# Performance work log

Hardware: AMD Instinct MI355X
Metric: run time of the kernel (lower is better)

Reference implementation:

```python
import math
import jax, jax.numpy as jnp
from jax import lax

D_MODEL = 1024
BATCH = 16
SEQ = 256
DEPTH = 2
DEC_BATCH = 4
DEC_SEQ = 2048
PAST_LEN = 256

GRID_W = 64
HEAD_DIM = 64
GQA_Q_HEADS = 8
GQA_KV_HEADS = 2
MLA_HEADS = 8
MLA_Q_RANK = 384
MLA_KV_RANK = 256
MLA_NOPE = 64
MLA_ROPE = 32
MLA_V = 64
HY_CH = 512
HY_ORDER = 2
HY_BANDS = 8
HY_EMB = 1 + 2 * HY_BANDS
HY_FFN = 64
HY_TARGET = 1e-2
HY_FAST_DECAY_PCT = 0.3
HY_SLOW_DECAY_PCT = 1.5
N_BRANCH = 3
BRANCH_W = 512
FFN_DIM = 2816
ROPE_THETA = 10000.0
Q_BLOCK = 128
EPS = 1e-6
MOD_CHUNKS = 6
SPLIT_SIZES = (GQA_Q_HEADS * HEAD_DIM, GQA_KV_HEADS * HEAD_DIM, GQA_KV_HEADS * HEAD_DIM,
               MLA_Q_RANK, MLA_KV_RANK, MLA_ROPE, 3 * HY_CH, N_BRANCH * D_MODEL)
IN_COLS = sum(SPLIT_SIZES)


def _split_points():
    pts, acc = [], 0
    for s in SPLIT_SIZES[:-1]:
        acc += s
        pts.append(acc)
    return pts


def rms_norm(x, g):
    xf = x.astype(jnp.float32)
    y = xf * lax.rsqrt(jnp.mean(xf * xf, axis=-1, keepdims=True) + EPS)
    return (y * g.astype(jnp.float32)).astype(x.dtype)


def grid_rope(L, rot_dim):
    rows = L // GRID_W
    row = jnp.repeat(jnp.arange(rows, dtype=jnp.float32), GRID_W)
    col = jnp.tile(jnp.arange(GRID_W, dtype=jnp.float32), rows)
    axis_dim = rot_dim // 2
    inv = ROPE_THETA ** (-jnp.arange(0, axis_dim, 2, dtype=jnp.float32) / axis_dim)
    ang = jnp.concatenate([row[:, None] * inv, col[:, None] * inv], axis=-1)
    return jnp.cos(ang), jnp.sin(ang)


def apply_rope(x, rope):
    cos, sin = rope
    shp = x.shape
    xr = x.astype(jnp.float32).reshape(shp[:-1] + (shp[-1] // 2, 2))
    x0, x1 = xr[..., 0], xr[..., 1]
    c = cos[:, None, :]
    s = sin[:, None, :]
    out = jnp.stack([x0 * c - x1 * s, x0 * s + x1 * c], axis=-1).reshape(shp)
    return out.astype(x.dtype)


def blocked_attention(q, k, v, scale):
    B, Lq, H, Dk = q.shape
    Hkv = k.shape[2]
    G = H // Hkv
    Dv = v.shape[-1]
    nb = Lq // Q_BLOCK
    qb = jnp.moveaxis(q.reshape(B, nb, Q_BLOCK, Hkv, G, Dk), 1, 0)

    def one_block(qblk):
        s = jnp.einsum("bqhgd,bkhd->bhgqk", qblk, k, preferred_element_type=jnp.float32) * scale
        p = jax.nn.softmax(s, axis=-1).astype(v.dtype)
        return jnp.einsum("bhgqk,bkhd->bqhgd", p, v)

    o = lax.map(one_block, qb)
    return jnp.moveaxis(o, 0, 1).reshape(B, Lq, H, Dv)


def dwconv3(x, w, b):
    xp = jnp.pad(x, ((0, 0), (1, 1), (0, 0)))
    return xp[:, :-2] * w[0] + xp[:, 1:-1] * w[1] + xp[:, 2:] * w[2] + b


def hyena_filters(L, w1, b1, w2, b2, w3, freq):
    f32 = jnp.float32
    t = jnp.arange(L, dtype=f32)
    tn = t / max(L - 1, 1)
    bands = jnp.linspace(1e-4, HY_BANDS - 1, HY_BANDS, dtype=f32)
    ang = (2.0 * math.pi / L) * t[:, None] * bands[None, :]
    z = jnp.concatenate([tn[:, None], jnp.cos(ang), -jnp.sin(ang)], axis=-1)
    freq = freq.astype(f32)
    h = jnp.sin(freq[0] * (z @ w1.astype(f32) + b1.astype(f32)))
    h = jnp.sin(freq[1] * (h @ w2.astype(f32) + b2.astype(f32)))
    h = (h @ w3.astype(f32)).reshape(L, 2, HY_ORDER, HY_CH)
    min_decay = math.log(HY_TARGET) / HY_FAST_DECAY_PCT
    max_decay = math.log(HY_TARGET) / HY_SLOW_DECAY_PCT
    deltas = jnp.abs(jnp.linspace(min_decay, max_decay, HY_CH, dtype=f32))
    window = jnp.exp(-tn[:, None] * deltas[None, :])
    h = h * window[:, None, None, :]
    fwd = h[:, 0]
    bwd = h[1:, 1]
    l1 = jnp.sum(jnp.abs(fwd), axis=0) + jnp.sum(jnp.abs(bwd), axis=0) + EPS
    fwd = fwd / l1
    bwd = bwd / l1
    kern = jnp.concatenate([fwd, jnp.zeros((1, HY_ORDER, HY_CH), f32), bwd[::-1]], axis=0)
    return jnp.fft.rfft(kern, axis=0)


def long_conv(u, kf):
    L = u.shape[1]
    uf = jnp.fft.rfft(u.astype(jnp.float32), n=2 * L, axis=1)
    return jnp.fft.irfft(uf * kf[None], n=2 * L, axis=1)[:, :L].astype(u.dtype)


def hyena_branch(hy_in, lp):
    L = hy_in.shape[1]
    u = dwconv3(hy_in, lp["hy_short_w"], lp["hy_short_b"])
    v, x1, x2 = jnp.split(u, 3, axis=-1)
    kf = hyena_filters(L, lp["hy_w1"], lp["hy_b1"], lp["hy_w2"], lp["hy_b2"], lp["hy_w3"], lp["hy_freq"])
    z = v
    for n, gate in enumerate((x1, x2)):
        z = gate * (long_conv(z, kf[:, n]) + lp["hy_bias"][n] * z)
    return z


def token_mixers(h, lp, ctx_cache, rope_a, rope_b):
    B, L, _ = h.shape
    proj = h @ lp["w_in"]
    q_a, k_a, v_a, cq, ckv, kpe, hy_in, gates = jnp.split(proj, _split_points(), axis=-1)
    q_a = rms_norm(q_a.reshape(B, L, GQA_Q_HEADS, HEAD_DIM), lp["gqa_q_norm"])
    k_a = rms_norm(k_a.reshape(B, L, GQA_KV_HEADS, HEAD_DIM), lp["gqa_k_norm"])
    v_a = v_a.reshape(B, L, GQA_KV_HEADS, HEAD_DIM)
    cq = rms_norm(cq, lp["mla_q_norm"])
    q_b = (cq @ lp["mla_w_uq"]).reshape(B, L, MLA_HEADS, MLA_NOPE + MLA_ROPE)
    q_nope, q_pe = q_b[..., :MLA_NOPE], q_b[..., MLA_NOPE:]
    ckv = rms_norm(ckv, lp["mla_kv_norm"])
    kpe = kpe[:, :, None, :]
    if ctx_cache is None:
        new_ctx = (k_a, v_a, ckv, kpe[:, :, 0])
        keys_a, vals_a, ckv_all, kpe_all = k_a, v_a, ckv, kpe
    else:
        new_ctx = None
        q_a = apply_rope(q_a, rope_a)
        q_pe = apply_rope(q_pe, rope_b)
        c_k, c_v, c_ckv, c_kpe = ctx_cache
        keys_a = jnp.concatenate([c_k, apply_rope(k_a, rope_a)], axis=1)
        vals_a = jnp.concatenate([c_v, v_a], axis=1)
        ckv_all = jnp.concatenate([c_ckv, ckv], axis=1)
        kpe_all = jnp.concatenate([c_kpe[:, :, None, :], apply_rope(kpe, rope_b)], axis=1)
    o_a = blocked_attention(q_a, keys_a, vals_a, HEAD_DIM ** -0.5).reshape(B, L, BRANCH_W)
    kv = (ckv_all @ lp["mla_w_ukv"]).reshape(B, -1, MLA_HEADS, MLA_NOPE + MLA_V)
    k_b = jnp.concatenate([kv[..., :MLA_NOPE], jnp.broadcast_to(kpe_all, kv.shape[:-1] + (MLA_ROPE,))], axis=-1)
    q_b = jnp.concatenate([q_nope, q_pe], axis=-1)
    o_b = blocked_attention(q_b, k_b, kv[..., MLA_NOPE:], (MLA_NOPE + MLA_ROPE) ** -0.5).reshape(B, L, BRANCH_W)
    o_c = hyena_branch(hy_in, lp)
    branches = jnp.einsum("nblc,ncd->nbld", jnp.stack([o_a, o_b, o_c]), lp["w_branch"])
    g = jax.nn.sigmoid(gates.reshape(B, L, N_BRANCH, D_MODEL))
    merged = jnp.einsum("blnd,nbld->bld", g, branches)
    return merged @ lp["w_out"], new_ctx


def conv_ffn(h, lp):
    u = dwconv3(h @ lp["ffn_up"], lp["ffn_conv_w"], lp["ffn_conv_b"])
    a, g = jnp.split(u, 2, axis=-1)
    return (jax.nn.silu(g) * a) @ lp["ffn_down"]


def trunk_layer(x, cond, lp, ctx_cache, rope_a, rope_b):
    mod = (jax.nn.silu(cond) @ lp["w_mod"] + lp["b_mod"])[:, None, :]
    sh1, sc1, g1, sh2, sc2, g2 = jnp.split(mod, MOD_CHUNKS, axis=-1)
    h = rms_norm(x, lp["norm1"]) * (1 + sc1) + sh1
    o, new_ctx = token_mixers(h, lp, ctx_cache, rope_a, rope_b)
    x = x + g1 * o
    h = rms_norm(x, lp["norm2"]) * (1 + sc2) + sh2
    x = x + g2 * conv_ffn(h, lp)
    return x, new_ctx


def setup_inputs(seed: int = 0) -> dict:
    key = jax.random.key(seed)
    keys = iter(jax.random.split(key, 48))
    f32 = jnp.float32
    D = D_MODEL

    def nrm(shape, scale):
        return jax.random.normal(next(keys), shape, f32) * scale

    def gain(shape):
        return 1.0 + nrm(shape, 0.05)

    return {
        "x_prompt": nrm((BATCH, SEQ, D), 1.0),
        "x_sample": nrm((DEC_BATCH, DEC_SEQ, D), 1.0),
        "cache_gqa_k": nrm((DEC_BATCH, DEPTH, PAST_LEN, GQA_KV_HEADS, HEAD_DIM), 1.0),
        "cache_gqa_v": nrm((DEC_BATCH, DEPTH, PAST_LEN, GQA_KV_HEADS, HEAD_DIM), 1.0),
        "cache_mla_ckv": nrm((DEC_BATCH, DEPTH, PAST_LEN, MLA_KV_RANK), 1.0),
        "cache_mla_kpe": nrm((DEC_BATCH, DEPTH, PAST_LEN, MLA_ROPE), 1.0),
        "c": nrm((DEC_BATCH, D), 1.0),
        "c_ctx": nrm((D,), 1.0),
        "w_mod": nrm((DEPTH, D, MOD_CHUNKS * D), 0.5 * D ** -0.5),
        "b_mod": nrm((DEPTH, MOD_CHUNKS * D), 0.01),
        "norm1": gain((DEPTH, D)),
        "norm2": gain((DEPTH, D)),
        "w_in": nrm((DEPTH, D, IN_COLS), D ** -0.5),
        "gqa_q_norm": gain((DEPTH, HEAD_DIM)),
        "gqa_k_norm": gain((DEPTH, HEAD_DIM)),
        "mla_q_norm": gain((DEPTH, MLA_Q_RANK)),
        "mla_kv_norm": gain((DEPTH, MLA_KV_RANK)),
        "mla_w_uq": nrm((DEPTH, MLA_Q_RANK, MLA_HEADS * (MLA_NOPE + MLA_ROPE)), MLA_Q_RANK ** -0.5),
        "mla_w_ukv": nrm((DEPTH, MLA_KV_RANK, MLA_HEADS * (MLA_NOPE + MLA_V)), MLA_KV_RANK ** -0.5),
        "hy_short_w": nrm((DEPTH, 3, 3 * HY_CH), 3 ** -0.5),
        "hy_short_b": nrm((DEPTH, 3 * HY_CH), 0.02),
        "hy_w1": nrm((DEPTH, HY_EMB, HY_FFN), HY_EMB ** -0.5),
        "hy_b1": nrm((DEPTH, HY_FFN), 0.1),
        "hy_w2": nrm((DEPTH, HY_FFN, HY_FFN), HY_FFN ** -0.5),
        "hy_b2": nrm((DEPTH, HY_FFN), 0.1),
        "hy_w3": nrm((DEPTH, HY_FFN, 2 * HY_ORDER * HY_CH), HY_FFN ** -0.5),
        "hy_freq": gain((DEPTH, 2, HY_FFN)),
        "hy_bias": nrm((DEPTH, HY_ORDER, HY_CH), 0.5),
        "w_branch": nrm((DEPTH, N_BRANCH, BRANCH_W, D), BRANCH_W ** -0.5),
        "w_out": nrm((DEPTH, D, D), D ** -0.5),
        "ffn_up": nrm((DEPTH, D, 2 * FFN_DIM), D ** -0.5),
        "ffn_conv_w": nrm((DEPTH, 3, 2 * FFN_DIM), 3 ** -0.5),
        "ffn_conv_b": nrm((DEPTH, 2 * FFN_DIM), 0.02),
        "ffn_down": nrm((DEPTH, FFN_DIM, D), FFN_DIM ** -0.5),
        "final_norm": gain((D,)),
    }


def reference(x_prompt, x_sample, cache_gqa_k, cache_gqa_v, cache_mla_ckv, cache_mla_kpe, c, c_ctx,
              w_mod, b_mod, norm1, norm2, w_in, gqa_q_norm, gqa_k_norm, mla_q_norm, mla_kv_norm,
              mla_w_uq, mla_w_ukv, hy_short_w, hy_short_b, hy_w1, hy_b1, hy_w2, hy_b2, hy_w3, hy_freq,
              hy_bias, w_branch, w_out, ffn_up, ffn_conv_w, ffn_conv_b, ffn_down, final_norm):
    L_lat = x_sample.shape[1]
    rope_a = grid_rope(L_lat, HEAD_DIM)
    rope_b = grid_rope(L_lat, MLA_ROPE)
    xp = x_prompt
# ... rest of the reference not shown
```

## Files before the change

kernel.hip:

```cpp
#include <hip/hip_runtime.h>
#include <hip/hip_cooperative_groups.h>
#include <cstdio>
#include <cstdint>
namespace cg = cooperative_groups;
namespace pg8 {
#define PG8_LAS __attribute__((address_space(3)))
typedef unsigned short bf16_t;
typedef short bf16x8 __attribute__((ext_vector_type(8)));
typedef float f32x4 __attribute__((ext_vector_type(4)));
typedef unsigned u32x4 __attribute__((ext_vector_type(4)));
constexpr int BM = 256, BK = 64, HALF = 128, HTB = HALF * BK * 2  , STAGE_BYTES = 8 * HTB, NXCD = 8, WGM = 8;

__host__ __device__ __forceinline__ int lds_byte(int r, int c) { const int st = (r >> 4) * 2 + (c >> 5), rr = r & 15, cc = c & 31, ob = rr * 64 + cc * 2; return st * 1024 + (ob ^ (((ob >> 9) & 1) << 5)); }
__host__ __device__ __forceinline__ void stage_rc(int b, int& R, int& C) { const int st = b / 1024, sb = b % 1024, swz = sb ^ (((sb >> 9) & 1) << 5); R = (st >> 1) * 16 + swz / 64; C = (st & 1) * 32 + (swz % 64) / 2; }
__host__ __device__ __forceinline__ int perm32(int rho) { const int n = rho >> 4, i = rho & 15; return 8 * (i >> 2) + 4 * n + (i & 3); }

struct Unit { int pm, pn, gi; };
struct Gemm { const bf16_t* A; const bf16_t* Bt; int M, N, K, lda, ldb; size_t gsA, gsB; };

struct StaticOrder {
    int nM, nN, nwg, G, c;
    __host__ __device__ void init(int M, int N, int G_, int c_) { nM = M / BM; nN = N / BM; nwg = nM * nN; G = G_; c = c_; }
    __host__ __device__ bool next(int i, Unit& u) const {
        const long L = (long)i * G + c; if (L >= nwg) return false;
// ... 74 lines not shown
            *(GAS u32x4*)(base + (size_t)(row0 + ai * HALF + m * 16) * 1024 + col0 + bj * HALF) = w; }
    }
};
struct EpiMerge {
    static constexpr bool PERM = true, AFTER_DRAIN = false;
    const bf16_t* S0; bf16_t* M;
    __device__ __forceinline__ void operator()(const f32x4 (&acc)[2][2][4][2], const Unit& u, int wr, int wc, int fr, int fq) const {
        const int row0 = u.pm * BM + wr * 64 + fr, col0 = u.pn * BM + wc * 32 + 8 * fq;
        const int MODE = u.gi; const bf16_t* S = (const bf16_t*)((const unsigned char*)S0 - (size_t)((u.gi + 1) >> 1) * (121u << 20) + (size_t)(u.gi >> 1) * (24u << 20));
        EPI_FOR { const size_t off = (size_t)(row0 + ai * HALF + m * 16) * 1024 + col0 + bj * HALF;
            const u32x4 sw = *(const GAS u32x4*)(S + off);
            f32x4 s0 = (f32x4){__uint_as_float(sw.x << 16), __uint_as_float(sw.x & 0xffff0000u), __uint_as_float(sw.y << 16), __uint_as_float(sw.y & 0xffff0000u)};
            f32x4 s1 = (f32x4){__uint_as_float(sw.z << 16), __uint_as_float(sw.z & 0xffff0000u), __uint_as_float(sw.w << 16), __uint_as_float(sw.w & 0xffff0000u)};
            f32x4 v0 = acc[ai][bj][m][0] * s0, v1 = acc[ai][bj][m][1] * s1;
            if (MODE >= 1) { const u32x4 mw = *(const GAS u32x4*)(M + off);
                v0 = v0 + (f32x4){__uint_as_float(mw.x << 16), __uint_as_float(mw.x & 0xffff0000u), __uint_as_float(mw.y << 16), __uint_as_float(mw.y & 0xffff0000u)};
                v1 = v1 + (f32x4){__uint_as_float(mw.z << 16), __uint_as_float(mw.z & 0xffff0000u), __uint_as_float(mw.w << 16), __uint_as_float(mw.w & 0xffff0000u)}; }
            u32x4 w; w.x = cvt_pk_bf16(v0[0], v0[1]); w.y = cvt_pk_bf16(v0[2], v0[3]); w.z = cvt_pk_bf16(v1[0], v1[1]); w.w = cvt_pk_bf16(v1[2], v1[3]); *(GAS u32x4*)(M + off) = w; }
    }
};
struct EpiResid {
    static constexpr bool PERM = true, AFTER_DRAIN = false;
    float* X; const float* gate;
    __device__ __forceinline__ void operator()(const f32x4 (&acc)[2][2][4][2], const Unit& u, int wr, int wc, int fr, int fq) const {
        const int row0 = u.pm * BM + wr * 64 + fr, col0 = u.pn * BM + wc * 32 + 8 * fq;
        const int mrow = (u.pm < 16) ? 0 : 1 + ((u.pm - 16) >> 3);
        const float* gp = gate + (size_t)mrow * 6144 + col0;
        f32x4 g[2][2];
#pragma unroll
        for (int bj = 0; bj < 2; ++bj) { g[bj][0] = *(const GAS f32x4*)(gp + bj * HALF); g[bj][1] = *(const GAS f32x4*)(gp + bj * HALF + 4); }
        EPI_FOR { float* xp = X + (size_t)(row0 + ai * HALF + m * 16) * 1024 + col0 + bj * HALF;
            const f32x4 x0 = *(const GAS f32x4*)xp, x1 = *(const GAS f32x4*)(xp + 4);
            *(GAS f32x4*)xp = x0 + g[bj][0] * acc[ai][bj][m][0]; *(GAS f32x4*)(xp + 4) = x1 + g[bj][1] * acc[ai][bj][m][1]; }
    }
};

template <class Epi, class Sched, bool ALIGN_EPI = false, bool SP2 = false>
__device__ __forceinline__ void gemm_phase(PG8_LAS unsigned char* lds, const Gemm g, const Sched& S, const Epi& E) {
    int tid_l = threadIdx.x; asm volatile("" : "+v"(tid_l));
    const int tid = tid_l, wid = __builtin_amdgcn_readfirstlane(tid >> 6), lane = tid & 63, wr = wid >> 2, wc = wid & 3, fr = lane & 15, fq = lane >> 4;
    const int K = g.K, nt = K / BK;
    unsigned voffA[2], voffB[2];
#pragma unroll
    for (int i = 0; i < 2; ++i) { int R, C; stage_rc(tid * 16 + i * 8192, R, C); const int Rb = Epi::PERM ? ((R & ~31) + perm32(R & 31)) : R;
        voffA[i] = (unsigned)(R * g.lda + C) * 2u; voffB[i] = (unsigned)(Rb * g.ldb + C) * 2u; }
    const size_t kstep = (size_t)(BK * 2);
    const size_t hstepA = (size_t)HALF * g.lda * 2, hstepB = (size_t)HALF * g.ldb * 2;
    const size_t tstepA = 2 * hstepA, tstepB = 2 * hstepB;
    const unsigned ldsw = (unsigned)wid * 1024u;
    const int aoff = lds_byte(wr * 64 + fr, fq * 8), boff = lds_byte(wc * 32 + fr, fq * 8);
#define PG8_SA(b, h) (((b) * 2 + (h)) * HTB)
#define PG8_SB(b, h) ((4 + (b) * 2 + (h)) * HTB)
#define PG8_STAGE(bufoff, gbase, voff) do { _Pragma("unroll") for (int _i = 0; _i < 2; ++_i) \
        __builtin_amdgcn_global_load_lds((const unsigned*)((const char*)(gbase) + (voff)[_i]), (PG8_LAS unsigned*)(lds + (bufoff) + ldsw + _i * 8192), 16, 0, 0); } while (0)
#define PG8_LDA(dst, b, h) do { _Pragma("unroll") for (int m = 0; m < 4; ++m) _Pragma("unroll") for (int k = 0; k < 2; ++k) dst[m][k] = *(const PG8_LAS bf16x8*)(lds + PG8_SA(b, h) + aoff + m * 2048 + k * 1024); } while (0)
#define PG8_LDB(dst, b, h) do { _Pragma("unroll") for (int n = 0; n < 2; ++n) _Pragma("unroll") for (int k = 0; k < 2; ++k) dst[n][k] = *(const PG8_LAS bf16x8*)(lds + PG8_SB(b, h) + boff + n * 2048 + k * 1024); } while (0)
#define PG8_MMA(ai, bj, At, Bt) do { __builtin_amdgcn_s_setprio(1); _Pragma("unroll") for (int m = 0; m < 4; ++m) _Pragma("unroll") for (int n = 0; n < 2; ++n) _Pragma("unroll") for (int k = 0; k < 2; ++k) \
        acc[ai][bj][m][n] = __builtin_amdgcn_mfma_f32_16x16x32_bf16(Bt[n][k], At[m][k], acc[ai][bj][m][n], 0, 0, 0); __builtin_amdgcn_s_setprio(0); } while (0)
#define PG8_WAIT_V(n) asm volatile("s_waitcnt vmcnt(" #n ")" ::: "memory")
#define PG8_WAIT_L(n) asm volatile("s_waitcnt lgkmcnt(" #n ")" ::: "memory")
#define PG8_BAR __builtin_amdgcn_s_barrier()
#define PG8_SCHED __builtin_amdgcn_sched_barrier(0)
    Unit cur, nxt; int ui = 0;
    if (!S.next(0, cur)) return;
    f32x4 acc[2][2][4][2];
#pragma unroll
// ... 62 lines not shown
        if (!has_next) break;
#pragma unroll
        for (int a = 0; a < 2; ++a)
#pragma unroll
            for (int b = 0; b < 2; ++b)
#pragma unroll
                for (int m = 0; m < 4; ++m)
#pragma unroll
                    for (int n = 0; n < 2; ++n) acc[a][b][m][n] = (f32x4){0.f, 0.f, 0.f, 0.f};
        cur = nxt; cA = nA; cB = nB; ++ui;
        if constexpr (ALIGN_EPI) { if (wr == 1) PG8_BAR; }
    }
    PG8_WAIT_V(0);
    if constexpr (!ALIGN_EPI) { if (wr == 0) PG8_BAR; }
    PG8_BAR;
    if constexpr (Epi::AFTER_DRAIN) { E.fused(acc, cur, wr, wc, fr, fq, lds, wid, lane); S.done(cur); }
#undef PG8_SA
#undef PG8_SB
#undef PG8_STAGE
#undef PG8_LDA
#undef PG8_LDB
#undef PG8_MMA
#undef PG8_WAIT_V
#undef PG8_WAIT_L
#undef PG8_BAR
#undef PG8_SCHED
}
}

constexpr int TCTX = 4096, TLAT = 8192, TT = 12288, DM = 1024, NKEYROWS = 13312;
constexpr float EPSN = 1e-6f;
constexpr size_t MiB = 1u << 20;
constexpr size_t WS_MOD = 0, MOD_BYTES = 2 * 5 * 6144 * 4, WS_BAR = 262144, BAR_REGION = 16384, ZERO_BYTES = WS_BAR + 5 * BAR_REGION;
constexpr size_t WS_HID = 1 * MiB;
constexpr size_t WS_WIN = 3 * MiB  , WS_WG = 11 * MiB  , WS_WUQ = 15 * MiB, WS_WKN = 16 * MiB, WS_WVV = 16 * MiB + 262144, WS_WB = 17 * MiB, WS_WO = 20 * MiB, WS_WUP = 22 * MiB, WS_WDN = 33 * MiB;
constexpr size_t WS_U = 39 * MiB, WS_ACT = 171 * MiB, WS_HBF = 171 * MiB  , WS_HBF1 = 165 * MiB  ;
constexpr size_t WS_QA = 39 * MiB, WS_KVR = 51 * MiB, WS_CQ = 57 * MiB, WS_CKVR = 69 * MiB, WS_HYR = 75 * MiB, WS_OA = 75 * MiB, WS_OB = 87 * MiB, WS_OC = 99 * MiB;
constexpr size_t WS_UT = 111 * MiB, WS_QB = 147 * MiB, WS_CKVALL = 189 * MiB, WS_KPEALL = 196 * MiB, WS_KNB = 197 * MiB, WS_VTB = 210 * MiB, WS_KA = 223 * MiB, WS_VTA = 227 * MiB;
constexpr size_t WS_S0 = 232 * MiB  , WS_S1 = 111 * MiB, WS_S2 = 135 * MiB, WS_MBF = 195 * MiB, WS_END = 256 * MiB;
constexpr int KA_LAT = 16 * 2 * 256 * 64;
constexpr int UT_LAT = 16 * 1536 * 256;
constexpr int OUT_K = 12582912, OUT_V = 13631488, OUT_CKV = 14680064, OUT_KPE = 16777216;
constexpr int LDS_BYTES = 147456;
constexpr int NPHASE = 24;

#ifndef GAS
#define GAS __attribute__((address_space(1)))
#endif
#define LAS __attribute__((address_space(3)))
typedef unsigned short bf16;
typedef unsigned v4u __attribute__((ext_vector_type(4)));
typedef unsigned v2u __attribute__((ext_vector_type(2)));
typedef float f32x4 __attribute__((ext_vector_type(4)));
typedef float f32x16 __attribute__((ext_vector_type(16)));
typedef short bf16x8 __attribute__((ext_vector_type(8)));
typedef short bf16x4 __attribute__((ext_vector_type(4)));
#define LDS_WAIT() asm volatile("s_waitcnt lgkmcnt(0)" ::: "memory")
__device__ __forceinline__ unsigned f2bf(float f) { unsigned u = __builtin_bit_cast(unsigned, f); return (u + 0x7fffu + ((u >> 16) & 1u)) >> 16; }
__device__ __forceinline__ unsigned pk2(float lo, float hi) { return f2bf(lo) | (f2bf(hi) << 16); }
__device__ __forceinline__ float bflo(unsigned w) { return __uint_as_float(w << 16); }
__device__ __forceinline__ float bfhi(unsigned w) { return __uint_as_float(w & 0xffff0000u); }
__device__ __forceinline__ float bf1(bf16 b) { return __uint_as_float(((unsigned)b) << 16); }
__device__ __forceinline__ void fsincos(float x, float& s, float& c) { float rev = x * 0.15915494309189535f; rev = rev - rintf(rev); s = __builtin_amdgcn_sinf(rev); c = __builtin_amdgcn_cosf(rev); }
__device__ __forceinline__ float fsin(float x) { float rev = x * 0.15915494309189535f; rev = rev - rintf(rev); return __builtin_amdgcn_sinf(rev); }
__device__ __forceinline__ float wave_sum(float v) {
#pragma unroll
// ... 157 lines not shown
        float acc[5] = {0.f, 0.f, 0.f, 0.f, 0.f};
#pragma unroll 8
        for (int kk = 0; kk < 64; ++kk) { const float w = wp[(size_t)kk * 6144];
#pragma unroll
            for (int r = 0; r < 5; ++r) acc[r] += sc[r * 64 + kk] * w; }
        const float bias = (kc == 0) ? a.in[9][l * 6144 + j] : 0.f;
#pragma unroll
        for (int r = 0; r < 5; ++r) atomicAdd(mod + (size_t)(l * 5 + r) * 6144 + j, acc[r] + bias);
        __syncthreads();
    }
    float* HID = (float*)(a.ws + WS_HID);
    for (int it = gw; it < 2 * 2304; it += NGW) {
        const int l = it / 2304, q = it % 2304; const int L = q < 256 ? 256 : 2048, t = q < 256 ? q : q - 256;
        const float tn = (float)t / (float)(L - 1);
        float zi = 0.f;
        if (lane == 0) zi = tn;
        else if (lane <= 16) { const int bi = (lane - 1) & 7; const float band = 1e-4f + (float)bi * ((7.f - 1e-4f) / 7.f); const float ang = (6.283185307179586f / (float)L) * (float)t * band; float s, c; fsincos(ang, s, c); zi = (lane <= 8) ? c : -s; }
        float s1 = a.in[22][l * 64 + lane];
#pragma unroll
        for (int i = 0; i < 17; ++i) s1 += __shfl(zi, i) * a.in[21][(l * 17 + i) * 64 + lane];
        const float h1 = fsin(a.in[26][(l * 2 + 0) * 64 + lane] * s1);
        float s2 = a.in[24][l * 64 + lane];
#pragma unroll 8
        for (int i = 0; i < 64; ++i) s2 += __shfl(h1, i) * a.in[23][(l * 64 + i) * 64 + lane];
        HID[(size_t)it * 64 + lane] = fsin(a.in[26][(l * 2 + 1) * 64 + lane] * s2);
    }
}

__device__ __forceinline__ void post_phase(const Args& a, int l, LAS unsigned char* lds, int bid, int G, int tid, int gw, int NGW, int gt, int NGT, int lane) {
    unsigned char* ws = a.ws;
    GAS bf16 *QA = (GAS bf16*)(ws + WS_QA), *KVR = (GAS bf16*)(ws + WS_KVR), *CQ = (GAS bf16*)(ws + WS_CQ), *CKVR = (GAS bf16*)(ws + WS_CKVR), *HYR = (GAS bf16*)(ws + WS_HYR);
    GAS bf16 *UT = (GAS bf16*)(ws + WS_UT), *CKVALL = (GAS bf16*)(ws + WS_CKVALL), *KPEALL = (GAS bf16*)(ws + WS_KPEALL), *KA = (GAS bf16*)(ws + WS_KA), *VTA = (GAS bf16*)(ws + WS_VTA);
    GAS float* outp = (GAS float*)a.out;
    for (int i = gt; i < 4 * 256 * 128; i += NGT) { const int b = i >> 15, p = (i >> 7) & 255, kvh = (i >> 6) & 1, d = i & 63;
        const size_t s = ((size_t)(b * 2 + l) * 256 + p) * 128 + kvh * 64 + d;
        KA[KA_LAT + ((b * 2 + kvh) * 2304 + p) * 64 + d] = (bf16)f2bf(a.in[2][s]);
        VTA[KA_LAT + ((b * 2 + kvh) * 64 + d) * 2304 + p] = (bf16)f2bf(a.in[3][s]); }
    for (int i = gt; i < 4 * 256 * 256; i += NGT) { const int b = i >> 16, p = (i >> 8) & 255, j = i & 255;
        CKVALL[(size_t)(TCTX + b * 2304 + p) * 256 + j] = (bf16)f2bf(a.in[4][((size_t)(b * 2 + l) * 256 + p) * 256 + j]); }
    for (int i = gt; i < 4 * 256 * 32; i += NGT) { const int b = i >> 13, p = (i >> 5) & 255, j = i & 31;
        KPEALL[(size_t)(TCTX + b * 2304 + p) * 32 + j] = (bf16)f2bf(a.in[5][((size_t)(b * 2 + l) * 256 + p) * 32 + j]); }
    const GAS float *gq = (const GAS float*)(a.in[13] + l * 64), *gk = (const GAS float*)(a.in[14] + l * 64), *gcq = (const GAS float*)(a.in[15] + l * 384), *gkv = (const GAS float*)(a.in[16] + l * 256);
    for (int row = gw; row < TT; row += NGW) {
        const bool lat = row >= TCTX;
        const int b = lat ? (row - TCTX) >> 11 : row >> 8, t = lat ? (row - TCTX) & 2047 : row & 255;
        const float grow = (float)(t >> 6), gcol = (float)(t & 63);
        const int keyrow = lat ? TCTX + b * 2304 + 256 + t : row;
        { v4u w = *(const GAS v4u*)(QA + (size_t)row * 512 + 8 * lane);
          float x[8] = {bflo(w.x), bfhi(w.x), bflo(w.y), bfhi(w.y), bflo(w.z), bfhi(w.z), bflo(w.w), bfhi(w.w)};
          float ss = 0.f;
#pragma unroll
          for (int j = 0; j < 8; ++j) ss += x[j] * x[j];
          ss += __shfl_xor(ss, 1); ss += __shfl_xor(ss, 2); ss += __shfl_xor(ss, 4);
          const float rs = rsqrtf(ss * (1.f / 64.f) + EPSN); const int d0 = 8 * (lane & 7);
#pragma unroll
          for (int j = 0; j < 8; ++j) x[j] = x[j] * rs * gq[d0 + j];
          if (lat) {
#pragma unroll
              for (int k = 0; k < 4; ++k) { const int i = 4 * (lane & 7) + k; const float inv = __builtin_amdgcn_exp2f(-(float)(i & 15) * (L2_10000 / 16.f)); rope2(x[2 * k], x[2 * k + 1], (i < 16 ? grow : gcol) * inv); } }
          *(GAS v4u*)(QA + (size_t)row * 512 + 8 * lane) = (v4u){pk2(x[0], x[1]), pk2(x[2], x[3]), pk2(x[4], x[5]), pk2(x[6], x[7])}; }
        { const v2u w = *(const GAS v2u*)(KVR + (size_t)row * 256 + 4 * lane);
          float x[4] = {bflo(w.x), bfhi(w.x), bflo(w.y), bfhi(w.y)};
          float ss = (x[0] * x[0] + x[1] * x[1]) + (x[2] * x[2] + x[3] * x[3]);
          ss += __shfl_xor(ss, 1); ss += __shfl_xor(ss, 2); ss += __shfl_xor(ss, 4); ss += __shfl_xor(ss, 8);
          const int kvh = (lane >> 4) & 1, d0 = 4 * (lane & 15);
          if (lane < 32) {
// ... 302 lines not shown
#define PHMASK 0x1fff
#endif
#define PH_ON(k) (((PHMASK) >> (k)) & 1)
#define L1_INV() do { asm volatile("s_waitcnt vmcnt(0)" ::: "memory"); __builtin_amdgcn_fence(__ATOMIC_ACQUIRE, "agent"); asm volatile("s_waitcnt vmcnt(0)" ::: "memory"); __syncthreads(); } while (0)
template <class T> __device__ __forceinline__ T* asglobal(T* p) { return (T*)(GAS T*)p; }
__global__ void __launch_bounds__(512, 2) mega_fwd(Args a) {
    extern __shared__ __attribute__((aligned(16))) unsigned char lds_raw[];
    LAS unsigned char* lds = (LAS unsigned char*)lds_raw;
    cg::grid_group grid = cg::this_grid();
    const int bid = blockIdx.x;
    using pg8::Gemm; using pg8::StaticOrder;
    const int ph_lo = a.ph_lo, ph_hi = a.ph_hi;
    volatile LAS unsigned* MISC = (volatile LAS unsigned*)(lds + LDS_BYTES - 64);
    if (threadIdx.x < 16) MISC[threadIdx.x] = 0u;
    __syncthreads();
    if (ph_hi > NPHASE) { __syncthreads(); grid.sync(); }
    XcdBarrier bar = xcd_barrier_post((unsigned*)(a.ws + WS_BAR + (size_t)a.li * BAR_REGION), MISC);
#pragma unroll 1
    for (int ph = ph_lo; ph < ph_hi; ++ph) {
        int tid = threadIdx.x; asm volatile("" : "+v"(tid));
        int G = gridDim.x; asm volatile("" : "+s"(G)); const int NGW = G * 8, NGT = G * 512;
        unsigned char* ws = a.ws; asm volatile("" : "+s"(ws));
#if defined(__HIP_DEVICE_COMPILE__)
#define ASSUME_GLOBAL(p) __builtin_assume(!__builtin_amdgcn_is_shared((const void*)(p)) && !__builtin_amdgcn_is_private((const void*)(p)))
#else
#define ASSUME_GLOBAL(p) ((void)0)
#endif
        ASSUME_GLOBAL(ws); ASSUME_GLOBAL(a.ws); ASSUME_GLOBAL(a.out);
#pragma unroll
        for (int i = 0; i < 35; ++i) ASSUME_GLOBAL(a.in[i]);
        const int lane = tid & 63, wave = __builtin_amdgcn_readfirstlane(tid >> 6), gw = bid * 8 + wave, gt = bid * 512 + tid;
        const int l = (ph >= 1 && ph < 23) ? (ph - 1) / 11 : 0, sub = (ph >= 1 && ph < 23) ? (ph - 1) % 11 : -1;
        float* mod = (float*)(ws + WS_MOD) + (size_t)l * 5 * 6144;
        if (PH_ON(11) && ph == 0) { p0_mod_hid(a, lds, bid, G, tid, gw, NGW, lane); wconv_phase(a, 0, 0, lds, gw, NGW, gt, NGT, wave, lane); }
        else if (PH_ON(12) && ph == 23) { norm_phase(a, 0, 2, false, gw, NGW, lane); }
        else if (PH_ON(0) && sub == 0) { if (l == 1) wconv_phase(a, 1, (G == 256) ? 2 : 0, lds, gw, NGW, gt, NGT, wave, lane);     norm_phase(a, l, 0, l == 0, gw, NGW, lane); }
        else if (PH_ON(1) && sub == 1) {
            Gemm g{(const bf16*)(ws + WS_HBF1), (const bf16*)(ws + WS_WIN), TT, 4096, 1024, 1024, 1024}; StaticOrder S; S.init(TT, 4096, G, bid);
            pg8::EpiSeg E{(bf16*)(ws + WS_QA), (bf16*)(ws + WS_KVR), (bf16*)(ws + WS_CQ), (bf16*)(ws + WS_CKVR), (bf16*)(ws + WS_HYR), (bf16*)(ws + WS_S0)};
            pg8::gemm_phase<pg8::EpiSeg, StaticOrder, true, true>(lds, g, S, E);
        }
        else if (PH_ON(2) && sub == 2) { post_phase(a, l, lds, bid, G, tid, gw, NGW, gt, NGT, lane); }
        else if (PH_ON(3) && sub == 3) {
#pragma unroll 1
            for (int q = 0; q < 3; ++q) {
                Gemm g; StaticOrder S; pg8::EpiStore<0> E;
                if (q == 0) { g = Gemm{(const bf16*)(ws + WS_CQ), (const bf16*)(ws + WS_WUQ), TT, 768, 384, 512, 384}; S.init(TT, 768, G, bid); E = pg8::EpiStore<0>{(bf16*)(ws + WS_QB), 768}; }
                else if (q == 1) { g = Gemm{(const bf16*)(ws + WS_CKVALL), (const bf16*)(ws + WS_WKN), NKEYROWS, 512, 256, 256, 256}; S.init(NKEYROWS, 512, G, (bid + G - 144 % G) % G); E = pg8::EpiStore<0>{(bf16*)(ws + WS_KNB), 512}; }
                else { g = Gemm{(const bf16*)(ws + WS_WVV), (const bf16*)(ws + WS_CKVALL), 512, NKEYROWS, 256, 256, 256}; S.init(512, NKEYROWS, G, (bid + G - 248 % G) % G); E = pg8::EpiStore<0>{(bf16*)(ws + WS_VTB), NKEYROWS}; }
                pg8::gemm_phase<pg8::EpiStore<0>, StaticOrder, true, true>(lds, g, S, E);
            }
        }
        else if (PH_ON(4) && sub == 4) {
            const bf16 *QA = (const bf16*)(ws + WS_QA), *QB = (const bf16*)(ws + WS_QB), *KA = (const bf16*)(ws + WS_KA), *VTA = (const bf16*)(ws + WS_VTA);
            const bf16 *KNB = (const bf16*)(ws + WS_KNB), *VTB = (const bf16*)(ws + WS_VTB), *KPE = (const bf16*)(ws + WS_KPEALL);
            bf16 *OA = (bf16*)(ws + WS_OA), *OB = (bf16*)(ws + WS_OB);
            const float slA = 0.125f * 1.4426950408889634f, slB = 0.10206207261596575f * 1.4426950408889634f;
            const int sel = a.pad;
            for (int it = bid; it < 1792; it += G) {
                { const bool is_hy = (it >= 512 && it < 1024) || it >= 1280; if ((sel == 1 && is_hy) || (sel == 2 && !is_hy)) continue; }
                if (it < 256 || (it >= 1024 && it < 1152)) {
                    const bool lat = it < 256; const int u = lat ? (G == 256 ? ((bid & 7) * 4 + (bid >> 6)) * 8 + ((bid >> 3) & 7) : it) : it - 1024;
                    const int b = lat ? u >> 6 : u >> 3, hh = lat ? (u >> 3) & 7 : u & 7, qb = lat ? u & 7 : 0;
                    const int row0 = lat ? TCTX + b * 2048 + qb * 256 : b * 256, key0 = lat ? TCTX + b * 2304 : b * 256;
                    attn_unit<96>(lds, tid, QB + (size_t)row0 * 768 + hh * 96, 768, KNB + (size_t)key0 * 512 + hh * 64, 512, KPE + (size_t)key0 * 32, VTB + (size_t)(hh * 64) * NKEYROWS + key0, NKEYROWS,
                                  lat ? 2304 : 256, OB + (size_t)row0 * 512 + hh * 64, 512, slB, lat, qb * 256);
                } else if (it < 512 || (it >= 1152 && it < 1280)) {
                    const bool lat = it < 512; const int u = lat ? (G == 256 ? ((bid & 7) * 4 + (bid >> 6)) * 8 + ((bid >> 3) & 7) : it - 256) : it - 1152;
                    const int b = lat ? u >> 6 : u >> 3, hh = lat ? (u >> 3) & 7 : u & 7, qb = lat ? u & 7 : 0, kvh = hh >> 2;
                    const int row0 = lat ? TCTX + b * 2048 + qb * 256 : b * 256, nk = lat ? 2304 : 256;
                    const size_t kbase = lat ? (size_t)KA_LAT + (size_t)(b * 2 + kvh) * 2304 * 64 : (size_t)(b * 2 + kvh) * 256 * 64;
                    attn_unit<64>(lds, tid, QA + (size_t)row0 * 512 + hh * 64, 512, KA + kbase, 64, nullptr, VTA + kbase, nk, nk, OA + (size_t)row0 * 512 + hh * 64, 512, slA, false, 0);
                } else if (it < 1024) { hyena_unit<true>(a, l, it - 512, lds, tid); }
                else { hyena_unit<false>(a, l, it - 1280, lds, tid); }
            }
        }
        else if (PH_ON(5) && sub == 5) {
            static_assert(WS_S1 + 121 * MiB == WS_S0 && WS_S2 + 97 * MiB == WS_S0, "gate buffer arithmetic");
            bf16 *S0 = (bf16*)(ws + WS_S0), *MBF = (bf16*)(ws + WS_MBF);
            { Gemm g{(const bf16*)(ws + WS_HBF1), (const bf16*)(ws + WS_WG), TT, 2048, 1024, 1024, 1024}; StaticOrder S; S.init(TT, 2048, G, bid);
              pg8::EpiGate E{S0}; pg8::gemm_phase<pg8::EpiGate, StaticOrder, true, true>(lds, g, S, E); }
            xcd_barrier(bar);
            { Gemm g{(const bf16*)(ws + WS_OA), (const bf16*)(ws + WS_WB), TT, 1024, 512, 512, 512, (size_t)TT * 512 * 2, (size_t)1024 * 512 * 2};
              pg8::BatchOrder<3> S; S.init(TT, 1024, G, bid);
              pg8::EpiMerge E{S0, MBF}; pg8::gemm_phase<pg8::EpiMerge, pg8::BatchOrder<3>, true, true>(lds, g, S, E); }
        }
        else if (PH_ON(6) && sub == 6) {
            Gemm g{(const bf16*)(ws + WS_MBF), (const bf16*)(ws + WS_WO), TT, 1024, 1024, 1024, 1024}; StaticOrder S; S.init(TT, 1024, G, bid);
            pg8::EpiResid E{a.out, mod + 2048}; pg8::gemm_phase<pg8::EpiResid, StaticOrder, true, true>(lds, g, S, E);
        }
        else if (PH_ON(7) && sub == 7) { norm_phase(a, l, 1, false, gw, NGW, lane); }
        else if (PH_ON(8) && sub == 8) {
            Gemm g{(const bf16*)(ws + WS_HBF), (const bf16*)(ws + WS_WUP), TT, 5632, 1024, 1024, 1024}; StaticOrder S; S.init(TT, 5632, G, bid);
            pg8::EpiStore<0> E{(bf16*)(ws + WS_U), 5632}; pg8::gemm_phase<pg8::EpiStore<0>, StaticOrder, true, true>(lds, g, S, E);
        }
        else if (PH_ON(9) && sub == 9) { ffnconv_phase(a, l, gt, NGT); }
        else if (PH_ON(10) && sub == 10) {
            Gemm g{(const bf16*)(ws + WS_ACT), (const bf16*)(ws + WS_WDN), TT, 1024, 2816, 2816, 2816}; StaticOrder S; S.init(TT, 1024, G, bid);
            pg8::EpiResid E{a.out, mod + 5120}; pg8::gemm_phase<pg8::EpiResid, StaticOrder, true, true>(lds, g, S, E);
            if (l == 0 && G == 256 && bid >= 192)
                wconv_phase(a, 1, 1, lds, (bid - 192) * 8 + wave, 64 * 8, (bid - 192) * 512 + tid, 64 * 512, wave, lane);
        }
#ifdef EXTRA_SYNCS
        for (int q = 0; q < EXTRA_SYNCS; ++q) { __syncthreads(); grid.sync(); }
#endif
        if (ph + 1 < ph_hi) xcd_barrier(bar);
    }
}

extern "C" void kernel_launch(void* const* d_in, const int* in_sizes, int n_in, void* d_out, int out_size, void* d_ws, size_t ws_size, hipStream_t stream) {
    static int grid = 0;
    if (grid == 0) {
        if (n_in != 35 || ws_size < WS_END) { fprintf(stderr, "kernel_launch: unexpected n_in %d / ws %zu\n", n_in, ws_size); grid = -1; return; }
        int dev = 0, cus = 0, per_cu = 0;
        if (hipGetDevice(&dev) != hipSuccess || hipDeviceGetAttribute(&cus, hipDeviceAttributeMultiprocessorCount, dev) != hipSuccess) { grid = -1; return; }
        if (hipFuncSetAttribute((const void*)mega_fwd, hipFuncAttributeMaxDynamicSharedMemorySize, LDS_BYTES) != hipSuccess) { fprintf(stderr, "kernel_launch: hipFuncSetAttribute failed\n"); grid = -1; return; }
        if (hipOccupancyMaxActiveBlocksPerMultiprocessor(&per_cu, (const void*)mega_fwd, 512, LDS_BYTES) != hipSuccess || per_cu < 1) { fprintf(stderr, "kernel_launch: occupancy query says %d\n", per_cu); per_cu = 1; }
        (void)hipGetLastError();
        grid = cus;
    }
    if (grid < 0) return;
    if (hipMemsetAsync((char*)d_ws + WS_MOD, 0, ZERO_BYTES, stream) != hipSuccess) { fprintf(stderr, "kernel_launch: memset failed\n"); return; }
    Args a{};
    for (int i = 0; i < 35; ++i) a.in[i] = (const float*)d_in[i];
    a.out = (float*)d_out; a.ws = (unsigned char*)d_ws;
#if defined(MK_PER_PHASE)
    for (int p = 0; p < NPHASE; ++p) { a.ph_lo = p; a.ph_hi = p + 1; a.li = 0; void* args[] = {&a};
        hipError_t e = hipLaunchCooperativeKernel((const void*)mega_fwd, dim3(grid), dim3(512), args, LDS_BYTES, stream);
        if (e != hipSuccess) { fprintf(stderr, "launch %d failed: %s\n", p, hipGetErrorString(e)); break; } }
#else
#if defined(PROBE_SUB)
#ifndef PROBE_SEL
#define PROBE_SEL 0
#endif
    { const int k0 = 1 + PROBE_SUB, k1 = 12 + PROBE_SUB; const int cuts[6][2] = {{0, k0 + 1}, {k0, k0 + 1}, {k0 + 1, k1 + 1}, {k1, k1 + 1}, {k1 + 1, NPHASE}, {0, 0}};
      for (int c = 0; c < 5; ++c) { a.ph_lo = cuts[c][0]; a.ph_hi = cuts[c][1]; a.li = c; a.pad = (c == 1 || c == 3) ? PROBE_SEL : 0; if (a.ph_lo >= a.ph_hi) continue; void* args[] = {&a};
          hipError_t e = hipLaunchCooperativeKernel((const void*)mega_fwd, dim3(grid), dim3(512), args, LDS_BYTES, stream);
          if (e != hipSuccess) { fprintf(stderr, "cooperative launch failed: %s\n", hipGetErrorString(e)); break; } } }
#elif defined(PROBE_CUTS)
// ... 12 lines not shown
```

Measured before the change: 2.029 ms.

## Fuse RMSNorm and modulation into residual GEMM epilogues with cross-block row reduction

Adds a residual-plus-RMSNorm epilogue for the output-projection and FFN-down GEMMs. The four column tiles of a row block share partial sums of squares through workspace slots and a spin counter. Each block then normalises, modulates and writes the bf16 input of the next GEMM, or the final normalised output on the last layer. This removes three separate norm phases and their grid barriers, and moves the layer-1 weight conversion into a later phase. The cost is inter-block spin-waiting, which assumes all four column tiles of a row are co-resident, plus extra global traffic for the slots.

```diff
diff --git a/kernel.hip b/kernel.hip
--- a/kernel.hip
+++ b/kernel.hip
@@ -130,6 +130,67 @@
         EPI_FOR { float* xp = X + (size_t)(row0 + ai * HALF + m * 16) * 1024 + col0 + bj * HALF;
             const f32x4 x0 = *(const GAS f32x4*)xp, x1 = *(const GAS f32x4*)(xp + 4);
             *(GAS f32x4*)xp = x0 + g[bj][0] * acc[ai][bj][m][0]; *(GAS f32x4*)(xp + 4) = x1 + g[bj][1] * acc[ai][bj][m][1]; }
+    }
+};
+
+struct EpiResNorm {
+    static constexpr bool PERM = true, AFTER_DRAIN = true;
+    float* X; const float* gate; const float* nw; const float* modn; int shoff, scoff; bf16_t* H; float* slots; unsigned* cnt; int mode;
+    __device__ __forceinline__ void fused(f32x4 (&acc)[2][2][4][2], const Unit& u, int wr, int wc, int fr, int fq, PG8_LAS unsigned char* lds, int wid, int lane) const {
+        const int tid = wid * 64 + lane;
+        const int row0 = u.pm * BM + wr * 64 + fr, col0 = u.pn * BM + wc * 32 + 8 * fq;
+        const int mrow = (u.pm < 16) ? 0 : 1 + ((u.pm - 16) >> 3);
+        PG8_LAS float* red = (PG8_LAS float*)lds;
+        PG8_LAS float* rsv = (PG8_LAS float*)(lds + 8192);
+        { const float* gp = gate + (size_t)mrow * 6144 + col0;
+          f32x4 g[2][2];
+#pragma unroll
+          for (int bj = 0; bj < 2; ++bj) { g[bj][0] = *(const GAS f32x4*)(gp + bj * HALF); g[bj][1] = *(const GAS f32x4*)(gp + bj * HALF + 4); }
+#pragma unroll
+          for (int ai = 0; ai < 2; ++ai)
+#pragma unroll
+              for (int m = 0; m < 4; ++m) { float ss = 0.f;
+#pragma unroll
+                  for (int bj = 0; bj < 2; ++bj) { const float* xp = X + (size_t)(row0 + ai * HALF + m * 16) * 1024 + col0 + bj * HALF;
+                      const f32x4 v0 = *(const GAS f32x4*)xp + g[bj][0] * acc[ai][bj][m][0], v1 = *(const GAS f32x4*)(xp + 4) + g[bj][1] * acc[ai][bj][m][1];
+                      acc[ai][bj][m][0] = v0; acc[ai][bj][m][1] = v1;
+                      ss += (v0[0] * v0[0] + v0[1] * v0[1]) + (v0[2] * v0[2] + v0[3] * v0[3]) + (v1[0] * v1[0] + v1[1] * v1[1]) + (v1[2] * v1[2] + v1[3] * v1[3]); }
+                  ss += __shfl_xor(ss, 16); ss += __shfl_xor(ss, 32);
+                  if (fq == 0) red[((wr * 4 + wc) * 8 + ai * 4 + m) * 16 + fr] = ss; } }
+        __syncthreads();
+        float* myslot = slots + (size_t)(u.pm * 4 + u.pn) * 256;
+        if (tid < 256) { const int ai = tid >> 7, w2 = (tid >> 6) & 1, m = (tid >> 4) & 3, f = tid & 15;
+            float t = 0.f;
+#pragma unroll
+            for (int c = 0; c < 4; ++c) t += red[((w2 * 4 + c) * 8 + ai * 4 + m) * 16 + f];
+            __hip_atomic_store(myslot + tid, t, __ATOMIC_RELAXED, __HIP_MEMORY_SCOPE_AGENT); }
+        asm volatile("s_waitcnt vmcnt(0)" ::: "memory");
+        __syncthreads();
+        unsigned* pc = cnt + (size_t)u.pm * 16;
+        if (tid == 0) { __hip_atomic_fetch_add(pc, 1u, __ATOMIC_RELAXED, __HIP_MEMORY_SCOPE_AGENT);
+            unsigned sp = 0; while (__hip_atomic_load(pc, __ATOMIC_RELAXED, __HIP_MEMORY_SCOPE_AGENT) < 4u && ++sp < (1u << 22)) __builtin_amdgcn_s_sleep(1); }
+        __syncthreads();
+        if (tid < 256) { float t = 0.f;
+#pragma unroll
+            for (int c = 0; c < 4; ++c) t += __hip_atomic_load(slots + (size_t)(u.pm * 4 + c) * 256 + tid, __ATOMIC_RELAXED, __HIP_MEMORY_SCOPE_AGENT);
+            rsv[tid] = rsqrtf(t * (1.f / 1024.f) + 1e-6f); }
+        __syncthreads();
+        const float* wp = nw + col0; const float* mp = modn + (size_t)mrow * 6144 + col0;
+#pragma unroll
+        for (int ai = 0; ai < 2; ++ai)
+#pragma unroll
+            for (int m = 0; m < 4; ++m) { const float rs = rsv[ai * 128 + wr * 64 + m * 16 + fr];
+#pragma unroll
+                for (int bj = 0; bj < 2; ++bj) { const size_t off = (size_t)(row0 + ai * HALF + m * 16) * 1024 + col0 + bj * HALF;
+                    const f32x4 v0 = acc[ai][bj][m][0], v1 = acc[ai][bj][m][1];
+                    const f32x4 w0 = *(const GAS f32x4*)(wp + bj * HALF), w1 = *(const GAS f32x4*)(wp + bj * HALF + 4);
+                    f32x4 y0 = v0 * rs * w0, y1 = v1 * rs * w1;
+                    if (mode == 1) { *(GAS f32x4*)(X + off) = y0; *(GAS f32x4*)(X + off + 4) = y1; }
+                    else { *(GAS f32x4*)(X + off) = v0; *(GAS f32x4*)(X + off + 4) = v1;
+                        const f32x4 c0 = *(const GAS f32x4*)(mp + scoff + bj * HALF), c1 = *(const GAS f32x4*)(mp + scoff + bj * HALF + 4), h0 = *(const GAS f32x4*)(mp + shoff + bj * HALF), h1 = *(const GAS f32x4*)(mp + shoff + bj * HALF + 4);
+                        y0 = y0 * (c0 + 1.f) + h0; y1 = y1 * (c1 + 1.f) + h1;
+                        u32x4 w; w.x = cvt_pk_bf16(y0[0], y0[1]); w.y = cvt_pk_bf16(y0[2], y0[3]); w.z = cvt_pk_bf16(y1[0], y1[1]); w.w = cvt_pk_bf16(y1[2], y1[3]);
+                        *(GAS u32x4*)(H + off) = w; } } }
     }
 };
 
@@ -258,6 +319,7 @@
 constexpr float EPSN = 1e-6f;
 constexpr size_t MiB = 1u << 20;
 constexpr size_t WS_MOD = 0, MOD_BYTES = 2 * 5 * 6144 * 4, WS_BAR = 262144, BAR_REGION = 16384, ZERO_BYTES = WS_BAR + 5 * BAR_REGION;
+constexpr size_t WS_CNT = 245760  , WS_SLOT = 2 * MiB + 262144  ;
 constexpr size_t WS_HID = 1 * MiB;
 constexpr size_t WS_WIN = 3 * MiB  , WS_WG = 11 * MiB  , WS_WUQ = 15 * MiB, WS_WKN = 16 * MiB, WS_WVV = 16 * MiB + 262144, WS_WB = 17 * MiB, WS_WO = 20 * MiB, WS_WUP = 22 * MiB, WS_WDN = 33 * MiB;
 constexpr size_t WS_U = 39 * MiB, WS_ACT = 171 * MiB, WS_HBF = 171 * MiB  , WS_HBF1 = 165 * MiB  ;
@@ -481,6 +543,7 @@
     GAS bf16 *QA = (GAS bf16*)(ws + WS_QA), *KVR = (GAS bf16*)(ws + WS_KVR), *CQ = (GAS bf16*)(ws + WS_CQ), *CKVR = (GAS bf16*)(ws + WS_CKVR), *HYR = (GAS bf16*)(ws + WS_HYR);
     GAS bf16 *UT = (GAS bf16*)(ws + WS_UT), *CKVALL = (GAS bf16*)(ws + WS_CKVALL), *KPEALL = (GAS bf16*)(ws + WS_KPEALL), *KA = (GAS bf16*)(ws + WS_KA), *VTA = (GAS bf16*)(ws + WS_VTA);
     GAS float* outp = (GAS float*)a.out;
+    if (l == 1 && G == 256) { wconv_phase(a, 1, 2, lds, gw, NGW, gt, NGT, tid >> 6, lane); __syncthreads(); }
     for (int i = gt; i < 4 * 256 * 128; i += NGT) { const int b = i >> 15, p = (i >> 7) & 255, kvh = (i >> 6) & 1, d = i & 63;
         const size_t s = ((size_t)(b * 2 + l) * 256 + p) * 128 + kvh * 64 + d;
         KA[KA_LAT + ((b * 2 + kvh) * 2304 + p) * 64 + d] = (bf16)f2bf(a.in[2][s]);
@@ -849,9 +912,12 @@
         const int lane = tid & 63, wave = __builtin_amdgcn_readfirstlane(tid >> 6), gw = bid * 8 + wave, gt = bid * 512 + tid;
         const int l = (ph >= 1 && ph < 23) ? (ph - 1) / 11 : 0, sub = (ph >= 1 && ph < 23) ? (ph - 1) % 11 : -1;
         float* mod = (float*)(ws + WS_MOD) + (size_t)l * 5 * 6144;
+        bool did = true;
         if (PH_ON(11) && ph == 0) { p0_mod_hid(a, lds, bid, G, tid, gw, NGW, lane); wconv_phase(a, 0, 0, lds, gw, NGW, gt, NGT, wave, lane); }
+        else if (PH_ON(12) && ph == 23 && G == 256) { did = false; }
         else if (PH_ON(12) && ph == 23) { norm_phase(a, 0, 2, false, gw, NGW, lane); }
-        else if (PH_ON(0) && sub == 0) { if (l == 1) wconv_phase(a, 1, (G == 256) ? 2 : 0, lds, gw, NGW, gt, NGT, wave, lane);     norm_phase(a, l, 0, l == 0, gw, NGW, lane); }
+        else if (PH_ON(0) && sub == 0 && l == 1 && G == 256) { did = false; }
+        else if (PH_ON(0) && sub == 0) { if (l == 1) wconv_phase(a, 1, 0, lds, gw, NGW, gt, NGT, wave, lane);     norm_phase(a, l, 0, l == 0, gw, NGW, lane); }
         else if (PH_ON(1) && sub == 1) {
             Gemm g{(const bf16*)(ws + WS_HBF1), (const bf16*)(ws + WS_WIN), TT, 4096, 1024, 1024, 1024}; StaticOrder S; S.init(TT, 4096, G, bid);
             pg8::EpiSeg E{(bf16*)(ws + WS_QA), (bf16*)(ws + WS_KVR), (bf16*)(ws + WS_CQ), (bf16*)(ws + WS_CKVR), (bf16*)(ws + WS_HYR), (bf16*)(ws + WS_S0)};
@@ -904,8 +970,11 @@
         }
         else if (PH_ON(6) && sub == 6) {
             Gemm g{(const bf16*)(ws + WS_MBF), (const bf16*)(ws + WS_WO), TT, 1024, 1024, 1024, 1024}; StaticOrder S; S.init(TT, 1024, G, bid);
-            pg8::EpiResid E{a.out, mod + 2048}; pg8::gemm_phase<pg8::EpiResid, StaticOrder, true, true>(lds, g, S, E);
-        }
+            if (G == 256) { pg8::EpiResNorm E{a.out, mod + 2048, a.in[11] + l * 1024, mod, 3072, 4096, (bf16*)(ws + WS_HBF), (float*)(ws + WS_SLOT), (unsigned*)(ws + WS_CNT) + (size_t)(l * 2) * 48 * 16, 0};
+                pg8::gemm_phase<pg8::EpiResNorm, StaticOrder, true, true>(lds, g, S, E); }
+            else { pg8::EpiResid E{a.out, mod + 2048}; pg8::gemm_phase<pg8::EpiResid, StaticOrder, true, true>(lds, g, S, E); }
+        }
+        else if (PH_ON(7) && sub == 7 && G == 256) { did = false; }
         else if (PH_ON(7) && sub == 7) { norm_phase(a, l, 1, false, gw, NGW, lane); }
         else if (PH_ON(8) && sub == 8) {
             Gemm g{(const bf16*)(ws + WS_HBF), (const bf16*)(ws + WS_WUP), TT, 5632, 1024, 1024, 1024}; StaticOrder S; S.init(TT, 5632, G, bid);
@@ -914,14 +983,18 @@
         else if (PH_ON(9) && sub == 9) { ffnconv_phase(a, l, gt, NGT); }
         else if (PH_ON(10) && sub == 10) {
             Gemm g{(const bf16*)(ws + WS_ACT), (const bf16*)(ws + WS_WDN), TT, 1024, 2816, 2816, 2816}; StaticOrder S; S.init(TT, 1024, G, bid);
-            pg8::EpiResid E{a.out, mod + 5120}; pg8::gemm_phase<pg8::EpiResid, StaticOrder, true, true>(lds, g, S, E);
+            if (G == 256) {
+                const float* modnext = (const float*)(ws + WS_MOD) + (size_t)5 * 6144;
+                pg8::EpiResNorm E{a.out, mod + 5120, (l == 0) ? a.in[10] + 1024 : a.in[34], modnext, 0, 1024, (bf16*)(ws + WS_HBF1), (float*)(ws + WS_SLOT), (unsigned*)(ws + WS_CNT) + (size_t)(l * 2 + 1) * 48 * 16, l};
+                pg8::gemm_phase<pg8::EpiResNorm, StaticOrder, true, true>(lds, g, S, E); }
+            else { pg8::EpiResid E{a.out, mod + 5120}; pg8::gemm_phase<pg8::EpiResid, StaticOrder, true, true>(lds, g, S, E); }
             if (l == 0 && G == 256 && bid >= 192)
                 wconv_phase(a, 1, 1, lds, (bid - 192) * 8 + wave, 64 * 8, (bid - 192) * 512 + tid, 64 * 512, wave, lane);
         }
 #ifdef EXTRA_SYNCS
         for (int q = 0; q < EXTRA_SYNCS; ++q) { __syncthreads(); grid.sync(); }
 #endif
-        if (ph + 1 < ph_hi) xcd_barrier(bar);
+        if (did && ph + 1 < ph_hi) xcd_barrier(bar);
     }
 }
 
```

New measurement: 2.004 ms. Within noise of the previous version (-1.2%).
